# Kernel optimization log

Hardware: AMD Instinct MI355X
Metric: run time of the kernel (lower is better)

The kernel has to match this reference:

```python
import math
import jax, jax.numpy as jnp
from jax import lax

D_MODEL = 1024
BATCH = 2
SEQ = 8192
DEPTH = 4

N_MIXERS = 3
D_FF = 2816
LN_EPS = 1e-5
DEEPNORM_ALPHA = (2 * DEPTH) ** 0.25
DEEPNORM_BETA = (8 * DEPTH) ** -0.25
MACARON_WEIGHT = 0.5

SSM_EXPAND = 2
SSM_D_INNER = SSM_EXPAND * D_MODEL
SSM_HEAD_DIM = 64
SSM_HEADS = SSM_D_INNER // SSM_HEAD_DIM
SSM_GROUPS = 4
SSM_HEADS_PER_GROUP = SSM_HEADS // SSM_GROUPS
SSM_D_STATE = 128
SSM_CONV = 4
SSM_CHUNK = 256
SSM_CONV_DIM = SSM_D_INNER + 2 * SSM_GROUPS * SSM_D_STATE
SSM_IN_DIM = 2 * SSM_D_INNER + 2 * SSM_GROUPS * SSM_D_STATE + SSM_HEADS

ATT_HEAD_DIM = 64
FOX_HEADS = D_MODEL // ATT_HEAD_DIM
FOX_Q_BLOCK = 128
MOBA_HEADS = D_MODEL // ATT_HEAD_DIM
MOBA_BLOCK = 256
MOBA_TOPK = 3
MOBA_Q_BLOCK = 32

N_SSM_LAYERS = (DEPTH + 2) // 3
N_FOX_LAYERS = (DEPTH + 1) // 3
N_MOBA_LAYERS = DEPTH // 3


def layer_norm(x, g, b):
    xf = x.astype(jnp.float32)
    mu = jnp.mean(xf, -1, keepdims=True)
    var = jnp.mean(jnp.square(xf - mu), -1, keepdims=True)
    return ((xf - mu) * lax.rsqrt(var + LN_EPS) * g + b).astype(x.dtype)


def swiglu(x, w_gate, w_up, w_down):
    return (jax.nn.silu(x @ w_gate) * (x @ w_up)) @ w_down


def segsum(a):
    T = a.shape[-1]
    cs = jnp.cumsum(a, axis=-1)
    diff = cs[..., :, None] - cs[..., None, :]
    return jnp.where(jnp.tril(jnp.ones((T, T), dtype=bool)), diff, -jnp.inf)


def ssd_chunked(xdt, adt, b, c):
    Bsz, S, G, R, P = xdt.shape
    N = b.shape[-1]
    Q = SSM_CHUNK
    nc = -(-S // Q)
    pad = nc * Q - S
    padseq = lambda t: jnp.pad(t, [(0, 0), (0, pad)] + [(0, 0)] * (t.ndim - 2))
    xdt, adt, b, c = padseq(xdt), padseq(adt), padseq(b), padseq(c)
    xdt = xdt.reshape(Bsz, nc, Q, G, R, P)
    b = b.reshape(Bsz, nc, Q, G, N)
    c = c.reshape(Bsz, nc, Q, G, N)
    a_t = adt.reshape(Bsz, nc, Q, G, R).transpose(0, 1, 3, 4, 2)
    a_cs = jnp.cumsum(a_t, axis=-1)
    decay_in = jnp.exp(segsum(a_t))
    cb = jnp.einsum('bclgn,bcsgn->bcgls', c, b)
    m = cb[:, :, :, None] * decay_in
    y_diag = jnp.einsum('bcgrls,bcsgrp->bclgrp', m, xdt)
    decay_to_end = jnp.exp(a_cs[..., -1:] - a_cs).transpose(0, 1, 4, 2, 3)
    states = jnp.einsum('bcsgn,bcsgrp->bcgrpn', b, xdt * decay_to_end[..., None])
    states = jnp.concatenate([jnp.zeros_like(states[:, :1]), states], axis=1)
    a_last = jnp.pad(a_cs[..., -1].transpose(0, 2, 3, 1), [(0, 0), (0, 0), (0, 0), (1, 0)])
    chunk_decay = jnp.exp(segsum(a_last))
    states = jnp.einsum('bgrzc,bcgrpn->bzgrpn', chunk_decay, states)[:, :-1]
    decay_out = jnp.exp(a_cs).transpose(0, 1, 4, 2, 3)
    y_off = jnp.einsum('bclgn,bcgrpn->bclgrp', c, states) * decay_out[..., None]
    return (y_diag + y_off).reshape(Bsz, nc * Q, G, R, P)[:, :S]


def mamba2_mixer(x, w_in, conv_w, conv_b, dt_bias, a_log, d_skip, norm_w, w_out):
    Bsz, S, _ = x.shape
    G, R, P, N = SSM_GROUPS, SSM_HEADS_PER_GROUP, SSM_HEAD_DIM, SSM_D_STATE
    f32 = jnp.float32
    zxbcdt = x @ w_in
    z, xbc, dt = jnp.split(zxbcdt, [SSM_D_INNER, SSM_D_INNER + SSM_CONV_DIM], axis=-1)
    xbc = lax.conv_general_dilated(
        xbc, conv_w[:, None, :], window_strides=(1,), padding=[(SSM_CONV - 1, 0)],
        dimension_numbers=('NWC', 'WIO', 'NWC'), feature_group_count=SSM_CONV_DIM) + conv_b
    xbc = jax.nn.silu(xbc)
    xs, b_ssm, c_ssm = jnp.split(xbc, [SSM_D_INNER, SSM_D_INNER + G * N], axis=-1)
    dt = jax.nn.softplus(dt.astype(f32) + dt_bias.astype(f32))
    a = -jnp.exp(a_log.astype(f32))
    xh = xs.astype(f32).reshape(Bsz, S, G, R, P)
    bg = b_ssm.astype(f32).reshape(Bsz, S, G, N)
    cg = c_ssm.astype(f32).reshape(Bsz, S, G, N)
    y = ssd_chunked(xh * dt.reshape(Bsz, S, G, R)[..., None], (dt * a).reshape(Bsz, S, G, R), bg, cg)
    y = y + xh * d_skip.astype(f32).reshape(G, R)[:, :, None]
    y = y.reshape(Bsz, S, SSM_D_INNER) * jax.nn.silu(z.astype(f32))
    yg = y.reshape(Bsz, S, G, SSM_D_INNER // G)
    yg = yg * lax.rsqrt(jnp.mean(jnp.square(yg), -1, keepdims=True) + LN_EPS)
    y = yg.reshape(Bsz, S, SSM_D_INNER) * norm_w
    return y.astype(x.dtype) @ w_out


def fox_attention(x, w_in, b_f, w_out):
    Bsz, S, _ = x.shape
    H, Dh, QB = FOX_HEADS, ATT_HEAD_DIM, FOX_Q_BLOCK
    f32 = jnp.float32
    proj = x @ w_in
    q, k, v, f_logit = jnp.split(proj, [H * Dh, 2 * H * Dh, 3 * H * Dh], axis=-1)
    to_heads = lambda t: t.reshape(Bsz, S, H, Dh).transpose(0, 2, 1, 3).astype(f32)
    q, k, v = to_heads(q), to_heads(k), to_heads(v)
    log_f = jax.nn.log_sigmoid(f_logit.astype(f32) + b_f.astype(f32))
    cum = jnp.cumsum(log_f, axis=1).transpose(0, 2, 1)
    scale = Dh ** -0.5
    kpos = jnp.arange(S)

    def block(i):
        start = i * QB
        qb = lax.dynamic_slice_in_dim(q, start, QB, axis=2)
        cq = lax.dynamic_slice_in_dim(cum, start, QB, axis=2)
        logits = jnp.einsum('bhqd,bhkd->bhqk', qb, k) * scale + (cq[..., :, None] - cum[..., None, :])
        qpos = start + jnp.arange(QB)
        logits = jnp.where(kpos[None, :] <= qpos[:, None], logits, -jnp.inf)
        p = jax.nn.softmax(logits, axis=-1)
        return jnp.einsum('bhqk,bhkd->bhqd', p, v)

    o = lax.map(block, jnp.arange(S // QB))
    o = o.transpose(1, 0, 3, 2, 4).reshape(Bsz, S, H * Dh)
    return o.astype(x.dtype) @ w_out


def moba_attention(x, w_in, w_out):
    Bsz, S, _ = x.shape
    H, Dh, L, QB = MOBA_HEADS, ATT_HEAD_DIM, MOBA_BLOCK, MOBA_Q_BLOCK
    f32 = jnp.float32
    proj = x @ w_in
    q, k, v = jnp.split(proj, [H * Dh, 2 * H * Dh], axis=-1)
    to_heads = lambda t: t.reshape(Bsz, S, H, Dh).transpose(0, 2, 1, 3).astype(f32)
    q, k, v = to_heads(q), to_heads(k), to_heads(v)
    nb = -(-S // L)
    pad = nb * L - S
    k_blk = jnp.pad(k, [(0, 0), (0, 0), (0, pad), (0, 0)]).reshape(Bsz, H, nb, L, Dh)
    v_blk = jnp.pad(v, [(0, 0), (0, 0), (0, pad), (0, 0)]).reshape(Bsz, H, nb, L, Dh)
    k_mean = jnp.mean(k_blk, axis=3)
    k_sel_n = min(MOBA_TOPK, nb)
    scale = Dh ** -0.5
    bi = jnp.arange(Bsz)[:, None, None, None]
    hi = jnp.arange(H)[None, :, None, None]
    blk_ids = jnp.arange(nb)

    def chunk(i):
        start = i * QB
        own = start // L
        qc = lax.dynamic_slice_in_dim(q, start, QB, axis=2)
        gate = jnp.einsum('bhqd,bhnd->bhqn', qc, k_mean)
        gate = jnp.where(blk_ids < own, gate, -jnp.inf)
        _, idx = lax.top_k(gate, k_sel_n)
        valid = jnp.arange(k_sel_n) < own
        k_sel = k_blk[bi, hi, idx]
        v_sel = v_blk[bi, hi, idx]
        s_past = jnp.einsum('bhqd,bhqnld->bhqnl', qc, k_sel) * scale
        s_past = jnp.where(valid[:, None], s_past, -jnp.inf).reshape(Bsz, H, QB, k_sel_n * L)
        k_own = lax.dynamic_index_in_dim(k_blk, own, axis=2, keepdims=False)
        v_own = lax.dynamic_index_in_dim(v_blk, own, axis=2, keepdims=False)
        s_own = jnp.einsum('bhqd,bhld->bhql', qc, k_own) * scale
        qpos = start + jnp.arange(QB)
        kpos = own * L + jnp.arange(L)
        s_own = jnp.where(kpos[None, :] <= qpos[:, None], s_own, -jnp.inf)
        p = jax.nn.softmax(jnp.concatenate([s_past, s_own], axis=-1), axis=-1)
        o = jnp.einsum('bhqm,bhqmd->bhqd', p[..., :k_sel_n * L], v_sel.reshape(Bsz, H, QB, k_sel_n * L, Dh))
        return o + jnp.einsum('bhql,bhld->bhqd', p[..., k_sel_n * L:], v_own)

    o = lax.map(chunk, jnp.arange(S // QB))
    o = o.transpose(1, 0, 3, 2, 4).reshape(Bsz, S, H * Dh)
    return o.astype(x.dtype) @ w_out


def setup_inputs(seed: int = 0) -> dict:
    key = jax.random.key(seed)
    ks = jax.random.split(key, 20)
    f32 = jnp.float32
    nrm = lambda k, shape, s: jax.random.normal(k, shape, f32) * s
    x = nrm(ks[0], (BATCH, SEQ, D_MODEL), 1.0)
    ffn_w_gate = nrm(ks[1], (DEPTH, 2, D_MODEL, D_FF), D_MODEL ** -0.5)
    ffn_w_up = nrm(ks[2], (DEPTH, 2, D_MODEL, D_FF), D_MODEL ** -0.5)
    ffn_w_down = nrm(ks[3], (DEPTH, 2, D_FF, D_MODEL), D_FF ** -0.5 * DEEPNORM_BETA)
    ln_g = 1.0 + nrm(ks[4], (DEPTH, 3, D_MODEL), 0.02)
    ln_b = nrm(ks[5], (DEPTH, 3, D_MODEL), 0.02)
    ssm_w_in = nrm(ks[6], (N_SSM_LAYERS, D_MODEL, SSM_IN_DIM), D_MODEL ** -0.5)
    ssm_conv_w = nrm(ks[7], (N_SSM_LAYERS, SSM_CONV, SSM_CONV_DIM), SSM_CONV ** -0.5)
    ssm_conv_b = nrm(ks[8], (N_SSM_LAYERS, SSM_CONV_DIM), 0.02)
    dt0 = jnp.exp(jax.random.uniform(ks[9], (N_SSM_LAYERS, SSM_HEADS), f32, math.log(1e-3), math.log(1e-1)))
    ssm_dt_bias = dt0 + jnp.log(-jnp.expm1(-dt0))
    ssm_a_log = jnp.log(jax.random.uniform(ks[10], (N_SSM_LAYERS, SSM_HEADS), f32, 1.0, 16.0))
    ssm_d = 1.0 + nrm(ks[11], (N_SSM_LAYERS, SSM_HEADS), 0.1)
    ssm_norm_w = 1.0 + nrm(ks[12], (N_SSM_LAYERS, SSM_D_INNER), 0.02)
    ssm_w_out = nrm(ks[13], (N_SSM_LAYERS, SSM_D_INNER, D_MODEL), SSM_D_INNER ** -0.5 * DEEPNORM_BETA)
    fox_w_in = nrm(ks[14], (N_FOX_LAYERS, D_MODEL, 3 * FOX_HEADS * ATT_HEAD_DIM + FOX_HEADS), D_MODEL ** -0.5)
    fox_b_f = jax.random.uniform(ks[15], (N_FOX_LAYERS, FOX_HEADS), f32, 1.0, 6.0)
    fox_w_out = nrm(ks[16], (N_FOX_LAYERS, FOX_HEADS * ATT_HEAD_DIM, D_MODEL), (FOX_HEADS * ATT_HEAD_DIM) ** -0.5 * DEEPNORM_BETA)
    moba_w_in = nrm(ks[17], (N_MOBA_LAYERS, D_MODEL, 3 * MOBA_HEADS * ATT_HEAD_DIM), D_MODEL ** -0.5)
    moba_w_out = nrm(ks[18], (N_MOBA_LAYERS, MOBA_HEADS * ATT_HEAD_DIM, D_MODEL), (MOBA_HEADS * ATT_HEAD_DIM) ** -0.5 * DEEPNORM_BETA)
    return {'x': x, 'ffn_w_gate': ffn_w_gate, 'ffn_w_up': ffn_w_up, 'ffn_w_down': ffn_w_down,
            'ln_g': ln_g, 'ln_b': ln_b,
            'ssm_w_in': ssm_w_in, 'ssm_conv_w': ssm_conv_w, 'ssm_conv_b': ssm_conv_b,
            'ssm_dt_bias': ssm_dt_bias, 'ssm_a_log': ssm_a_log, 'ssm_d': ssm_d,
            'ssm_norm_w': ssm_norm_w, 'ssm_w_out': ssm_w_out,
            'fox_w_in': fox_w_in, 'fox_b_f': fox_b_f, 'fox_w_out': fox_w_out,
            'moba_w_in': moba_w_in, 'moba_w_out': moba_w_out}


# ... rest of the reference not shown
```

## Files before the change

### kernel.hip

```cpp
#include <hip/hip_runtime.h>
#include <hip/hip_cooperative_groups.h>
#include <cstdio>
#include <cstdint>
namespace cg = cooperative_groups;
#ifndef MK_MULTI
#define MK_MULTI 0
#endif
namespace pg8 {
#define PG8_LAS __attribute__((address_space(3)))
typedef unsigned short bf16_t;
typedef short bf16x8 __attribute__((ext_vector_type(8)));
typedef float f32x4 __attribute__((ext_vector_type(4)));
typedef unsigned u32x4 __attribute__((ext_vector_type(4)));
constexpr int BM = 256, BK = 64, HALF = 128, HTB = HALF * BK * 2  , STAGE_BYTES = 8 * HTB, NXCD = 8, WGM = 8;

__host__ __device__ __forceinline__ int lds_byte(int r, int c) { const int st = (r >> 4) * 2 + (c >> 5), rr = r & 15, cc = c & 31, ob = rr * 64 + cc * 2; return st * 1024 + (ob ^ (((ob >> 9) & 1) << 5)); }
__host__ __device__ __forceinline__ void stage_rc(int b, int& R, int& C) { const int st = b / 1024, sb = b % 1024, swz = sb ^ (((sb >> 9) & 1) << 5); R = (st >> 1) * 16 + swz / 64; C = (st & 1) * 32 + (swz % 64) / 2; }
__host__ __device__ __forceinline__ int perm32(int rho) { const int n = rho >> 4, i = rho & 15; return 8 * (i >> 2) + 4 * n + (i & 3); }

struct Unit { int pm, pn; };
struct Gemm { const bf16_t* A; const bf16_t* Bt; int M, N, K; };

struct StaticOrder {
    int nM, nN, nwg, G, c;
    __host__ __device__ void init(int M, int N, int G_, int c_) { nM = M / BM; nN = N / BM; nwg = nM * nN; G = G_; c = c_; }
    __host__ __device__ bool next(int i, Unit& u) const {
        const long L = (long)i * G + c; if (L >= nwg) return false;
        int wgid = (int)L; { const int q = nwg / NXCD, r = nwg % NXCD, xcd = wgid % NXCD, off = wgid / NXCD; wgid = (xcd < r ? xcd * (q + 1) : r * (q + 1) + (xcd - r) * q) + off; }
        const int nig = WGM * nN, gid = wgid / nig, fm = gid * WGM, gsz = (nM - fm) < WGM ? (nM - fm) : WGM;
        u.pm = fm + ((wgid % nig) % gsz); u.pn = (wgid % nig) / gsz; return true;
    }
    __device__ __forceinline__ void a_ready(const Unit&) const {}
    __device__ __forceinline__ void done(const Unit&) const {}
};
template <class Epi, class Sched, bool ALIGN_EPI = false, bool SP2 = false>
__device__ __forceinline__ void gemm_phase(PG8_LAS unsigned char* lds, const Gemm g, const Sched& S, const Epi& E) {
    const int tid = threadIdx.x, wid = __builtin_amdgcn_readfirstlane(tid >> 6), lane = tid & 63, wr = wid >> 2, wc = wid & 3, fr = lane & 15, fq = lane >> 4;
    const int K = g.K, nt = K / BK;
    unsigned voffA[2], voffB[2];
#pragma unroll
    for (int i = 0; i < 2; ++i) { int R, C; stage_rc(tid * 16 + i * 8192, R, C); const int Rb = Epi::PERM ? ((R & ~31) + perm32(R & 31)) : R;
        voffA[i] = (unsigned)(R * K + C) * 2u; voffB[i] = (unsigned)(Rb * K + C) * 2u; }
    const size_t kstep = (size_t)(BK * 2);
    const size_t hstep = (size_t)HALF * K * 2;
    const size_t tstep = 2 * hstep;
    const unsigned ldsw = (unsigned)wid * 1024u;
    const int aoff = lds_byte(wr * 64 + fr, fq * 8), boff = lds_byte(wc * 32 + fr, fq * 8);
#define PG8_SA(b, h) (((b) * 2 + (h)) * HTB)
#define PG8_SB(b, h) ((4 + (b) * 2 + (h)) * HTB)
#define PG8_STAGE(bufoff, gbase, voff) do { _Pragma("unroll") for (int _i = 0; _i < 2; ++_i) \
        __builtin_amdgcn_global_load_lds((const unsigned*)((const char*)(gbase) + (voff)[_i]), (PG8_LAS unsigned*)(lds + (bufoff) + ldsw + _i * 8192), 16, 0, 0); } while (0)
#define PG8_LDA(dst, b, h) do { _Pragma("unroll") for (int m = 0; m < 4; ++m) _Pragma("unroll") for (int k = 0; k < 2; ++k) dst[m][k] = *(const PG8_LAS bf16x8*)(lds + PG8_SA(b, h) + aoff + m * 2048 + k * 1024); } while (0)
#define PG8_LDB(dst, b, h) do { _Pragma("unroll") for (int n = 0; n < 2; ++n) _Pragma("unroll") for (int k = 0; k < 2; ++k) dst[n][k] = *(const PG8_LAS bf16x8*)(lds + PG8_SB(b, h) + boff + n * 2048 + k * 1024); } while (0)
#define PG8_MMA(ai, bj, At, Bt) do { __builtin_amdgcn_s_setprio(1); _Pragma("unroll") for (int m = 0; m < 4; ++m) _Pragma("unroll") for (int n = 0; n < 2; ++n) _Pragma("unroll") for (int k = 0; k < 2; ++k) \
        acc[ai][bj][m][n] = __builtin_amdgcn_mfma_f32_16x16x32_bf16(Bt[n][k], At[m][k], acc[ai][bj][m][n], 0, 0, 0); __builtin_amdgcn_s_setprio(0); } while (0)
#define PG8_WAIT_V(n) asm volatile("s_waitcnt vmcnt(" #n ")" ::: "memory")
#define PG8_WAIT_L(n) asm volatile("s_waitcnt lgkmcnt(" #n ")" ::: "memory")
#define PG8_BAR __builtin_amdgcn_s_barrier()
#define PG8_SCHED __builtin_amdgcn_sched_barrier(0)
    Unit cur, nxt; int ui = 0;
    if (!S.next(0, cur)) return;
    f32x4 acc[2][2][4][2];
#pragma unroll
    for (int a = 0; a < 2; ++a)
#pragma unroll
        for (int b = 0; b < 2; ++b)
#pragma unroll
            for (int m = 0; m < 4; ++m)
#pragma unroll
                for (int n = 0; n < 2; ++n) acc[a][b][m][n] = (f32x4){0.f, 0.f, 0.f, 0.f};
    bf16x8 At[4][2], B0[2][2], B1[2][2];
    const char* cA = (const char*)g.A + (size_t)cur.pm * tstep; const char* cB = (const char*)g.Bt + (size_t)cur.pn * tstep;
    S.a_ready(cur);
    if constexpr (SP2) {
        PG8_STAGE(PG8_SB(0, 0), cB, voffB); PG8_STAGE(PG8_SB(0, 1), cB + hstep, voffB); PG8_STAGE(PG8_SA(0, 0), cA, voffA); PG8_STAGE(PG8_SA(0, 1), cA + hstep, voffA);
        if (wr == 1) PG8_BAR;
        PG8_WAIT_V(2); PG8_BAR;
        PG8_STAGE(PG8_SB(1, 0), cB + kstep, voffB); PG8_STAGE(PG8_SA(1, 0), cA + kstep, voffA); PG8_STAGE(PG8_SB(1, 1), cB + hstep + kstep, voffB);
        PG8_WAIT_V(6); PG8_BAR;
    } else {
        PG8_STAGE(PG8_SB(0, 0), cB, voffB); PG8_STAGE(PG8_SA(0, 0), cA, voffA); PG8_STAGE(PG8_SB(0, 1), cB + hstep, voffB); PG8_STAGE(PG8_SA(0, 1), cA + hstep, voffA);
        if (wr == 1) PG8_BAR;
        PG8_WAIT_V(4); PG8_BAR;
        PG8_STAGE(PG8_SB(1, 0), cB + kstep, voffB); PG8_STAGE(PG8_SA(1, 0), cA + kstep, voffA); PG8_STAGE(PG8_SB(1, 1), cB + hstep + kstep, voffB);
        PG8_WAIT_V(6); PG8_BAR;
    }
    for (;;) {
        const bool has_next = S.next(ui + 1, nxt);
        const char* nA = has_next ? (const char*)g.A + (size_t)nxt.pm * tstep : cA; const char* nB = has_next ? (const char*)g.Bt + (size_t)nxt.pn * tstep : cB;
        for (int t = 0; t < nt; t += 2) {
            const bool last = (t == nt - 2);
            const char* a1 = cA + (size_t)(t + 1) * kstep;
            const char* a2 = last ? nA : cA + (size_t)(t + 2) * kstep; const char* b2 = last ? nB : cB + (size_t)(t + 2) * kstep;
            const char* a3 = a2 + kstep; const char* b3 = b2 + kstep;
            if (last && has_next) S.a_ready(nxt);
            if constexpr (SP2) {
            PG8_LDB(B0, 0, 0); PG8_LDB(B1, 0, 1); PG8_SCHED; PG8_LDA(At, 0, 0); PG8_STAGE(PG8_SA(1, 1), a1 + hstep, voffA);
            PG8_WAIT_V(8); PG8_WAIT_L(0); PG8_BAR; PG8_MMA(0, 0, At, B0); PG8_MMA(0, 1, At, B1); PG8_BAR; PG8_SCHED;
            PG8_LDA(At, 0, 1); PG8_STAGE(PG8_SB(0, 0), b2, voffB); PG8_STAGE(PG8_SB(0, 1), b2 + hstep, voffB); PG8_STAGE(PG8_SA(0, 0), a2, voffA);
            PG8_WAIT_V(8); PG8_WAIT_L(0); PG8_BAR; PG8_MMA(1, 0, At, B0); PG8_MMA(1, 1, At, B1); PG8_BAR; PG8_SCHED;
            PG8_LDB(B0, 1, 0); PG8_LDB(B1, 1, 1); PG8_SCHED; PG8_LDA(At, 1, 0); PG8_STAGE(PG8_SA(0, 1), a2 + hstep, voffA);
            PG8_WAIT_V(8); PG8_WAIT_L(0); PG8_BAR; PG8_MMA(0, 0, At, B0); PG8_MMA(0, 1, At, B1); PG8_BAR; PG8_SCHED;
            PG8_LDA(At, 1, 1); PG8_STAGE(PG8_SB(1, 0), b3, voffB); PG8_STAGE(PG8_SB(1, 1), b3 + hstep, voffB); PG8_STAGE(PG8_SA(1, 0), a3, voffA);
            PG8_WAIT_V(8); PG8_WAIT_L(0); PG8_BAR; PG8_MMA(1, 0, At, B0); PG8_MMA(1, 1, At, B1); PG8_BAR; PG8_SCHED;
            } else {
            PG8_LDB(B0, 0, 0); PG8_SCHED; PG8_LDA(At, 0, 0); PG8_STAGE(PG8_SA(1, 1), a1 + hstep, voffA);
            PG8_WAIT_L(8); PG8_BAR; PG8_WAIT_L(0); PG8_MMA(0, 0, At, B0); PG8_BAR; PG8_SCHED;
            PG8_LDB(B1, 0, 1); PG8_STAGE(PG8_SB(0, 0), b2, voffB);
            PG8_BAR; PG8_WAIT_L(0); PG8_MMA(0, 1, At, B1); PG8_BAR;
            PG8_LDA(At, 0, 1); PG8_STAGE(PG8_SA(0, 0), a2, voffA);
            PG8_BAR; PG8_WAIT_L(0); PG8_MMA(1, 0, At, B0); PG8_BAR; PG8_SCHED;
            PG8_STAGE(PG8_SB(0, 1), b2 + hstep, voffB);
            PG8_WAIT_V(6); PG8_BAR; PG8_MMA(1, 1, At, B1); PG8_BAR;
            PG8_LDB(B0, 1, 0); PG8_SCHED; PG8_LDA(At, 1, 0); PG8_STAGE(PG8_SA(0, 1), a2 + hstep, voffA);
            PG8_WAIT_L(8); PG8_BAR; PG8_WAIT_L(0); PG8_MMA(0, 0, At, B0); PG8_BAR; PG8_SCHED;
            PG8_LDB(B1, 1, 1); PG8_STAGE(PG8_SB(1, 0), b3, voffB);
            PG8_BAR; PG8_WAIT_L(0); PG8_MMA(0, 1, At, B1); PG8_BAR;
            PG8_LDA(At, 1, 1); PG8_STAGE(PG8_SA(1, 0), a3, voffA);
            PG8_BAR; PG8_WAIT_L(0); PG8_MMA(1, 0, At, B0); PG8_BAR; PG8_SCHED;
            PG8_STAGE(PG8_SB(1, 1), b3 + hstep, voffB);
            PG8_WAIT_V(6); PG8_BAR; PG8_MMA(1, 1, At, B1); PG8_BAR;
            }
        }
        if constexpr (ALIGN_EPI) { if (wr == 0) PG8_BAR; }
        if constexpr (!Epi::AFTER_DRAIN) { E(acc, cur, wr, wc, fr, fq); S.done(cur); }
        if (!has_next) break;
#pragma unroll
        for (int a = 0; a < 2; ++a)
#pragma unroll
            for (int b = 0; b < 2; ++b)
#pragma unroll
                for (int m = 0; m < 4; ++m)
#pragma unroll
                    for (int n = 0; n < 2; ++n) acc[a][b][m][n] = (f32x4){0.f, 0.f, 0.f, 0.f};
        cur = nxt; cA = nA; cB = nB; ++ui;
        if constexpr (ALIGN_EPI) { if (wr == 1) PG8_BAR; }
    }
    PG8_WAIT_V(0);
    if constexpr (!ALIGN_EPI) { if (wr == 0) PG8_BAR; }
    PG8_BAR;
    if constexpr (Epi::AFTER_DRAIN) { E.fused(acc, cur, wr, wc, fr, fq, lds, wid, lane); S.done(cur); }
#undef PG8_SA
#undef PG8_SB
#undef PG8_STAGE
#undef PG8_LDA
#undef PG8_LDB
#undef PG8_MMA
#undef PG8_WAIT_V
#undef PG8_WAIT_L
#undef PG8_BAR
#undef PG8_SCHED
}
}

#define LAS __attribute__((address_space(3)))
typedef unsigned short bf16;
typedef float f32x4 __attribute__((ext_vector_type(4)));
typedef float f32x16 __attribute__((ext_vector_type(16)));
typedef short bf16x8 __attribute__((ext_vector_type(8)));
typedef unsigned u32x4 __attribute__((ext_vector_type(4)));
typedef unsigned u32x2 __attribute__((ext_vector_type(2)));
typedef float f32x2_t __attribute__((ext_vector_type(2)));
typedef __bf16 bf16x2_t __attribute__((ext_vector_type(2)));

constexpr int SEQ = 8192, MTOK = 16384, DM = 1024, DFF = 2816;
constexpr float ALPHA = 1.6817928305074290f;
constexpr float LOG2E = 1.4426950408889634f;
constexpr float QSCALE = 0.125f * LOG2E;
constexpr float LN_EPS = 1e-5f;
constexpr size_t MiB = 1u << 20;
constexpr size_t WS_WGU0 = 0, WS_WD0 = 11 * MiB, WS_WGU1 = 33 * MiB / 2, WS_WD1 = 55 * MiB / 2, WS_WIN = 33 * MiB, WS_WOUT = 87 * MiB / 2;
constexpr size_t WS_H16 = 48 * MiB, WS_BM = 48 * MiB, WS_CM = 64 * MiB;
constexpr size_t WS_Z = 80 * MiB, WS_Q = 80 * MiB, WS_K = 112 * MiB, WS_ACT = 80 * MiB;
constexpr size_t WS_XBC = 144 * MiB, WS_ST = 144 * MiB, WS_SIN = 208 * MiB, WS_VT = 144 * MiB, WS_O = 176 * MiB;
constexpr size_t WS_XT = 240 * MiB, WS_Y = 240 * MiB, WS_BT = 304 * MiB, WS_YD = 320 * MiB;
constexpr size_t WS_DT = 384 * MiB, WS_ACS = 386 * MiB, WS_LF = 388 * MiB, WS_CUM = 389 * MiB, WS_KM = 390 * MiB, WS_END = 392 * MiB;
constexpr int LDS_BYTES = 147456;

__device__ __forceinline__ unsigned pk2(float lo, float hi) { f32x2_t v = {lo, hi}; bf16x2_t b = __builtin_convertvector(v, bf16x2_t); return __builtin_bit_cast(unsigned, b); }
__device__ __forceinline__ float bflo(unsigned x) { return __uint_as_float(x << 16); }
__device__ __forceinline__ float bfhi(unsigned x) { return __uint_as_float(x & 0xffff0000u); }
__device__ __forceinline__ float siluf(float v) { return v / (1.f + __expf(-v)); }
__device__ __forceinline__ int crow(int r, int hi) { return (r & 3) + 8 * (r >> 2) + 4 * hi; }
__device__ __forceinline__ float wave_sum(float v) {
#pragma unroll
    for (int o = 1; o < 64; o <<= 1) v += __shfl_xor(v, o);
    return v;
}

struct Args {
    const float *x, *wg, *wu, *wd, *lng, *lnb, *ssm_win, *ssm_cw, *ssm_cb, *ssm_dtb, *ssm_alog, *ssm_d, *ssm_nw, *ssm_wout,
        *fox_win, *fox_bf, *fox_wout, *moba_win, *moba_wout;
    float* out; unsigned char* ws; int ph_lo, ph_hi;
};

struct Epi {
    static constexpr bool PERM = false, AFTER_DRAIN = false;
    int mode; float w;
    float* out; unsigned char* ws; const float* bias;
    __device__ __forceinline__ void operator()(const pg8::f32x4 (&acc)[2][2][4][2], const pg8::Unit& u, int wr, int wc, int fr, int fq) const {
        const int row0 = u.pm * 256 + wr * 64 + fr;
        const int bb = u.pm >> 5;
        if (mode == 0) {
            const int colh = u.pn * 128 + wc * 32 + 4 * fq;
#pragma unroll
            for (int ai = 0; ai < 2; ++ai)
#pragma unroll
                for (int m = 0; m < 4; ++m) {
                    bf16* rp = (bf16*)(ws + WS_ACT) + (size_t)(row0 + ai * 128 + m * 16) * DFF + colh;
#pragma unroll
                    for (int n = 0; n < 2; ++n) {
                        const f32x4 g = acc[ai][0][m][n], uu = acc[ai][1][m][n];
                        u32x2 v; v.x = pk2(siluf(g[0]) * uu[0], siluf(g[1]) * uu[1]); v.y = pk2(siluf(g[2]) * uu[2], siluf(g[3]) * uu[3]);
                        *(u32x2*)(rp + 16 * n) = v;
                    }
                    asm volatile("" ::: "memory");
                }
        } else if (mode == 1) {
            const int col0 = u.pn * 256 + wc * 32 + 4 * fq;
#pragma unroll
            for (int ai = 0; ai < 2; ++ai)
#pragma unroll
                for (int m = 0; m < 4; ++m) {
                    float* rp = out + (size_t)(row0 + ai * 128 + m * 16) * DM + col0;
#pragma unroll
                    for (int bj = 0; bj < 2; ++bj)
#pragma unroll
                        for (int n = 0; n < 2; ++n) {
                            f32x4* p = (f32x4*)(rp + bj * 128 + 16 * n);
                            const f32x4 v = *p; *p = v * ALPHA + acc[ai][bj][m][n] * w;
                        }
                    asm volatile("" ::: "memory");
                }
        } else if (mode == 2) {
            if (u.pn < 20) {
                bf16* base; int ld, colt;
                if (u.pn < 8) { base = (bf16*)(ws + WS_Z); ld = 2048; colt = u.pn * 256; } else { base = (bf16*)(ws + WS_XBC); ld = 3072; colt = (u.pn - 8) * 256; }
                const int col0 = colt + wc * 32 + 4 * fq;
#pragma unroll
                for (int ai = 0; ai < 2; ++ai)
#pragma unroll
                    for (int m = 0; m < 4; ++m) {
                        bf16* rp = base + (size_t)(row0 + ai * 128 + m * 16) * ld + col0;
#pragma unroll
                        for (int bj = 0; bj < 2; ++bj)
#pragma unroll
                            for (int n = 0; n < 2; ++n) {
                                const f32x4 a = acc[ai][bj][m][n]; u32x2 v; v.x = pk2(a[0], a[1]); v.y = pk2(a[2], a[3]);
                                *(u32x2*)(rp + bj * 128 + 16 * n) = v;
                            }
                        asm volatile("" ::: "memory");
                    }
            } else if (wc == 0) {
#pragma unroll
                for (int n = 0; n < 2; ++n) {
                    const int hd = 16 * n + 4 * fq;
#pragma unroll
                    for (int j = 0; j < 4; ++j) {
                        const float bsv = bias[hd + j];
                        float* dp = (float*)(ws + WS_DT) + (size_t)(bb * 32 + hd + j) * SEQ;
#pragma unroll
                        for (int ai = 0; ai < 2; ++ai)
#pragma unroll
                            for (int m = 0; m < 4; ++m) {
                                const int s = (row0 + ai * 128 + m * 16) & (SEQ - 1);
                                const float xv = acc[ai][0][m][n][j] + bsv;
                                dp[s] = xv > 20.f ? xv : log1pf(__expf(xv));
                            }
                    }
                }
            }
        } else {
            if (u.pn < 8) {
                bf16* base = (bf16*)(ws + (u.pn < 4 ? WS_Q : WS_K)); const float sc = u.pn < 4 ? QSCALE : 1.f;
                const int col0 = (u.pn & 3) * 256 + wc * 32 + 4 * fq;
#pragma unroll
                for (int ai = 0; ai < 2; ++ai)
#pragma unroll
                    for (int m = 0; m < 4; ++m) {
                        bf16* rp = base + (size_t)(row0 + ai * 128 + m * 16) * DM + col0;
#pragma unroll
                        for (int bj = 0; bj < 2; ++bj)
#pragma unroll
                            for (int n = 0; n < 2; ++n) {
                                const f32x4 a = acc[ai][bj][m][n] * sc; u32x2 v; v.x = pk2(a[0], a[1]); v.y = pk2(a[2], a[3]);
                                *(u32x2*)(rp + bj * 128 + 16 * n) = v;
                            }
                        asm volatile("" ::: "memory");
                    }
            } else if (u.pn < 12) {
#pragma unroll
                for (int bj = 0; bj < 2; ++bj)
#pragma unroll
                    for (int n = 0; n < 2; ++n) {
                        const int c = (u.pn - 8) * 256 + bj * 128 + wc * 32 + 16 * n + 4 * fq;
#pragma unroll
                        for (int j = 0; j < 4; ++j) {
                            bf16* vp = (bf16*)(ws + WS_VT) + (size_t)((bb * 16 + ((c + j) >> 6)) * 64 + ((c + j) & 63)) * SEQ;
#pragma unroll
                            for (int ai = 0; ai < 2; ++ai)
#pragma unroll
                                for (int m = 0; m < 4; ++m) {
                                    const int s = (row0 + ai * 128 + m * 16) & (SEQ - 1);
                                    vp[s] = (bf16)(pk2(acc[ai][bj][m][n][j], 0.f) & 0xffffu);
                                }
                        }
                    }
            } else if (wc == 0 && fq < 4) {
#pragma unroll
                for (int j = 0; j < 4; ++j) {
                    const int hd = 4 * fq + j; const float bsv = bias[hd];
                    float* dp = (float*)(ws + WS_LF) + (size_t)(bb * 16 + hd) * SEQ;
#pragma unroll
                    for (int ai = 0; ai < 2; ++ai)
#pragma unroll
                        for (int m = 0; m < 4; ++m) {
                            const int s = (row0 + ai * 128 + m * 16) & (SEQ - 1);
                            const float xv = acc[ai][0][m][0][j] + bsv;
                            dp[s] = xv >= 0.f ? -log1pf(__expf(-xv)) : xv - log1pf(__expf(xv));
                        }
                }
            }
        }
    }
};

struct EpiRes {
    static constexpr bool PERM = false, AFTER_DRAIN = false;
// ... 378 lines not shown
        const int qb = (ui == 0) ? sx : (ui == 1) ? 15 - sx : (ui == 2) ? 16 + sx : 31 - sx;
        const int b = bh >> 4, h = bh & 15;
        const int q0 = qb * 256, qw = q0 + wid * 32, q = qw + r32;
        __syncthreads();
        bf16x8 qf[4];
#pragma unroll
        for (int d0 = 0; d0 < 4; ++d0) qf[d0] = *(const bf16x8*)(Q + (size_t)(b * SEQ + q) * DM + h * 64 + 16 * d0 + 8 * hi);
        unsigned selmask = 0xffffffffu;
        if (!FOX) {
            *(LAS f32x4*)(lds + L_KM + tid * 16) = *(const f32x4*)(KM + (size_t)bh * 2048 + tid * 4);
            if (tid == 0) *(LAS unsigned*)(lds + L_UM) = 0u;
            __syncthreads();
            float qv[32];
#pragma unroll
            for (int d0 = 0; d0 < 4; ++d0) { const u32x4 t = __builtin_bit_cast(u32x4, qf[d0]);
                qv[d0 * 8 + 0] = bflo(t.x); qv[d0 * 8 + 1] = bfhi(t.x); qv[d0 * 8 + 2] = bflo(t.y); qv[d0 * 8 + 3] = bfhi(t.y);
                qv[d0 * 8 + 4] = bflo(t.z); qv[d0 * 8 + 5] = bfhi(t.z); qv[d0 * 8 + 6] = bflo(t.w); qv[d0 * 8 + 7] = bfhi(t.w); }
            float v1 = NEG, v2 = NEG, v3 = NEG; int i1 = -1, i2 = -1, i3 = -1;
            for (int j = 0; j < qb; ++j) {
                float part = 0.f;
#pragma unroll
                for (int d0 = 0; d0 < 4; ++d0) {
                    const f32x4 k0 = *(LAS f32x4*)(lds + L_KM + (j * 64 + 16 * d0 + 8 * hi) * 4), k1 = *(LAS f32x4*)(lds + L_KM + (j * 64 + 16 * d0 + 8 * hi + 4) * 4);
                    part += qv[d0 * 8 + 0] * k0[0] + qv[d0 * 8 + 1] * k0[1] + qv[d0 * 8 + 2] * k0[2] + qv[d0 * 8 + 3] * k0[3]
                          + qv[d0 * 8 + 4] * k1[0] + qv[d0 * 8 + 5] * k1[1] + qv[d0 * 8 + 6] * k1[2] + qv[d0 * 8 + 7] * k1[3];
                }
                const float gsc = part + __shfl_xor(part, 32);
                if (gsc > v1) { v3 = v2; i3 = i2; v2 = v1; i2 = i1; v1 = gsc; i1 = j; }
                else if (gsc > v2) { v3 = v2; i3 = i2; v2 = gsc; i2 = j; }
                else if (gsc > v3) { v3 = gsc; i3 = j; }
            }
            selmask = (i1 >= 0 ? (1u << i1) : 0u) | (i2 >= 0 ? (1u << i2) : 0u) | (i3 >= 0 ? (1u << i3) : 0u);
            __hip_atomic_fetch_or((LAS unsigned*)(lds + L_UM), selmask, __ATOMIC_RELAXED, __HIP_MEMORY_SCOPE_WORKGROUP);
            __syncthreads();
        }
        if (tid == 0) {
            unsigned um = FOX ? ((qb == 0) ? 0u : (0xffffffffu >> (32 - qb))) : *(LAS unsigned*)(lds + L_UM);
            um |= (1u << qb);
            int n = 0;
            for (int j = 0; j <= qb; ++j) if ((um >> j) & 1u) { *(LAS int*)(lds + L_BL + 4 + 4 * n) = j; ++n; }
            *(LAS int*)(lds + L_BL) = n;
        }
        __syncthreads();
        const int NTT = 4 * *(LAS int*)(lds + L_BL);
        float cq = 0.f;
        if (FOX) cq = CUM[(size_t)bh * SEQ + q];
        float m = NEG, lsum = 0.f;
        f32x16 o[2]; o[0] = f32x16{}; o[1] = f32x16{};
        const int srow = tid >> 3, spc = tid & 7;
        const bf16* kg = K + (size_t)(b * SEQ + srow) * DM + h * 64 + spc * 8;
        const bf16* vg = VT + (size_t)(bh * 64 + srow) * SEQ + spc * 8;
        const float* cg_ = CUM + (size_t)bh * SEQ + (tid & 63);
        u32x4 kreg, vreg; float creg = 0.f;
        {
            const int blk = *(LAS int*)(lds + L_BL + 4); const int k0 = blk * 256;
            kreg = *(const u32x4*)(kg + (size_t)k0 * DM); vreg = *(const u32x4*)(vg + k0);
            if (FOX && tid < 64) creg = cg_[k0];
            *(LAS u32x4*)(lds + L_K + srow * 144 + spc * 16) = kreg; *(LAS u32x4*)(lds + L_V + srow * 144 + spc * 16) = vreg;
            if (FOX && tid < 64) *(LAS float*)(lds + L_CK + tid * 4) = creg;
        }
        __syncthreads();
        for (int ti = 0; ti < NTT; ++ti) {
            const int cur = ti & 1;
            const int blk = *(LAS int*)(lds + L_BL + 4 + 4 * (ti >> 2)); const int k0 = blk * 256 + (ti & 3) * 64;
            const bool more = ti + 1 < NTT;
            if (more) {
                const int nblk = *(LAS int*)(lds + L_BL + 4 + 4 * ((ti + 1) >> 2)); const int nk0 = nblk * 256 + ((ti + 1) & 3) * 64;
                kreg = *(const u32x4*)(kg + (size_t)nk0 * DM); vreg = *(const u32x4*)(vg + nk0);
                if (FOX && tid < 64) creg = cg_[nk0];
            }
            const bool isown = (blk == qb);
            bool active;
            if (isown) active = (k0 <= qw + 31);
            else active = FOX ? true : (__ballot((selmask >> blk) & 1u) != 0ull);
            if (active) {
                const LAS unsigned char* kb = lds + L_K + cur * 9216; const LAS unsigned char* vb = lds + L_V + cur * 9216;
                f32x16 s0 = f32x16{}, s1 = f32x16{};
#pragma unroll
                for (int d0 = 0; d0 < 4; ++d0) {
                    const bf16x8 kf0 = *(const LAS bf16x8*)(kb + r32 * 144 + (16 * d0 + 8 * hi) * 2);
                    const bf16x8 kf1 = *(const LAS bf16x8*)(kb + (32 + r32) * 144 + (16 * d0 + 8 * hi) * 2);
                    s0 = __builtin_amdgcn_mfma_f32_32x32x16_bf16(kf0, qf[d0], s0, 0, 0, 0);
                    s1 = __builtin_amdgcn_mfma_f32_32x32x16_bf16(kf1, qf[d0], s1, 0, 0, 0);
                }
                if (FOX) {
                    const LAS unsigned char* cb = lds + L_CK + cur * 256;
#pragma unroll
                    for (int i = 0; i < 4; ++i) {
                        const f32x4 c0 = *(const LAS f32x4*)(cb + (8 * i + 4 * hi) * 4), c1 = *(const LAS f32x4*)(cb + (32 + 8 * i + 4 * hi) * 4);
#pragma unroll
                        for (int t = 0; t < 4; ++t) { s0[4 * i + t] += cq - c0[t]; s1[4 * i + t] += cq - c1[t]; }
                    }
                }
                if (isown) {
#pragma unroll
                    for (int r = 0; r < 16; ++r) { const int key = k0 + crow(r, hi); if (key > q) s0[r] = NEG; if (key + 32 > q) s1[r] = NEG; }
                } else if (!FOX) {
                    if (!((selmask >> blk) & 1u)) {
#pragma unroll
                        for (int r = 0; r < 16; ++r) { s0[r] = NEG; s1[r] = NEG; }
                    }
                }
                float mx = fmaxf(s0[0], s1[0]);
#pragma unroll
                for (int r = 1; r < 16; ++r) mx = fmaxf(mx, fmaxf(s0[r], s1[r]));
                mx = fmaxf(mx, __shfl_xor(mx, 32));
                const float mnew = fmaxf(m, mx);
                const float msafe = (mnew == NEG) ? 0.f : mnew;
                const float f = __builtin_amdgcn_exp2f(m - msafe);
                m = mnew;
                float ps = 0.f;
#pragma unroll
                for (int r = 0; r < 16; ++r) { s0[r] = __builtin_amdgcn_exp2f(s0[r] - msafe); s1[r] = __builtin_amdgcn_exp2f(s1[r] - msafe); ps += s0[r] + s1[r]; }
                lsum = lsum * f + ps;
#pragma unroll
                for (int r = 0; r < 16; ++r) { o[0][r] *= f; o[1][r] *= f; }
#pragma unroll
                for (int kt = 0; kt < 2; ++kt)
#pragma unroll
                    for (int ks = 0; ks < 2; ++ks) {
                        u32x4 pw;
                        if (kt == 0) { pw.x = pk2(s0[8 * ks], s0[8 * ks + 1]); pw.y = pk2(s0[8 * ks + 2], s0[8 * ks + 3]); pw.z = pk2(s0[8 * ks + 4], s0[8 * ks + 5]); pw.w = pk2(s0[8 * ks + 6], s0[8 * ks + 7]); }
                        else { pw.x = pk2(s1[8 * ks], s1[8 * ks + 1]); pw.y = pk2(s1[8 * ks + 2], s1[8 * ks + 3]); pw.z = pk2(s1[8 * ks + 4], s1[8 * ks + 5]); pw.w = pk2(s1[8 * ks + 6], s1[8 * ks + 7]); }
                        const bf16x8 pf = __builtin_bit_cast(bf16x8, pw);
#pragma unroll
                        for (int d0 = 0; d0 < 2; ++d0) {
                            const LAS unsigned char* vp = vb + (32 * d0 + r32) * 144 + (32 * kt + 16 * ks + 4 * hi) * 2;
                            const u32x2 xa = *(const LAS u32x2*)vp, xb = *(const LAS u32x2*)(vp + 16);
                            const bf16x8 vf = __builtin_bit_cast(bf16x8, (u32x4){xa.x, xa.y, xb.x, xb.y});
                            o[d0] = __builtin_amdgcn_mfma_f32_32x32x16_bf16(vf, pf, o[d0], 0, 0, 0);
                        }
                    }
            }
            if (more) {
                const int nb = cur ^ 1;
                *(LAS u32x4*)(lds + L_K + nb * 9216 + srow * 144 + spc * 16) = kreg; *(LAS u32x4*)(lds + L_V + nb * 9216 + srow * 144 + spc * 16) = vreg;
                if (FOX && tid < 64) *(LAS float*)(lds + L_CK + nb * 256 + tid * 4) = creg;
            }
            __syncthreads();
        }
        lsum += __shfl_xor(lsum, 32);
        const float inv = 1.f / lsum;
        bf16* op = O + (size_t)(b * SEQ + q) * DM + h * 64;
#pragma unroll
        for (int d0 = 0; d0 < 2; ++d0)
#pragma unroll
            for (int i = 0; i < 4; ++i) {
                u32x2 p; p.x = pk2(o[d0][4 * i] * inv, o[d0][4 * i + 1] * inv); p.y = pk2(o[d0][4 * i + 2] * inv, o[d0][4 * i + 3] * inv);
                *(u32x2*)(op + 32 * d0 + 8 * i + 4 * hi) = p;
            }
    }
}

enum { OP_INIT = 0, OP_FFN_UP, OP_FFN_DOWN, OP_LN, OP_SSM_IN, OP_CONV, OP_DIAG, OP_SCAN, OP_YOFF, OP_MIX_OUT, OP_ATT_IN, OP_AUX, OP_ATTN };
constexpr int N_PHASES = 49;

__global__ void __launch_bounds__(512, 2) fwd_mega(Args a) {
    extern __shared__ __attribute__((aligned(16))) unsigned char smem[];
    LAS unsigned char* lds = (LAS unsigned char*)smem;
    cg::grid_group grid = cg::this_grid();
    const int tid0 = threadIdx.x;
    const int G0 = gridDim.x, bid0 = blockIdx.x;
    for (int ph = a.ph_lo; ph < a.ph_hi; ++ph) {
        int tid = tid0, G = G0, bid = bid0; unsigned char* ws = a.ws;
        asm volatile("" : "+v"(tid)); asm volatile("" : "+s"(G), "+s"(bid), "+s"(ws));
        const int lane = tid & 63, wid = __builtin_amdgcn_readfirstlane(tid >> 6);
        const int gw = bid * 8 + wid, NGW = G * 8;
        int L = 0, op = OP_INIT, sub = 0;
        if (ph > 0) {
            int p = ph - 1;
            if (p >= 35) { L = 3; p -= 35; } else if (p >= 24) { L = 2; p -= 24; } else if (p >= 13) { L = 1; p -= 13; } else L = 0;
            const bool ssm = (L % 3) == 0;
            const int nmix = ssm ? 7 : 5;
            if (p < 3) { op = p == 0 ? OP_FFN_UP : p == 1 ? OP_FFN_DOWN : OP_LN; sub = 0; }
            else if (p < 3 + nmix) {
                const int q = p - 3;
                if (ssm) { op = q == 0 ? OP_SSM_IN : q == 1 ? OP_CONV : q == 2 ? OP_DIAG : q == 3 ? OP_SCAN : q == 4 ? OP_YOFF : q == 5 ? OP_MIX_OUT : OP_LN; }
                else { op = q == 0 ? OP_ATT_IN : q == 1 ? OP_AUX : q == 2 ? OP_ATTN : q == 3 ? OP_MIX_OUT : OP_LN; }
                sub = 1;
            } else { const int q = p - 3 - nmix; op = q == 0 ? OP_FFN_UP : q == 1 ? OP_FFN_DOWN : OP_LN; sub = (op == OP_LN) ? 2 : 1; }
        }
        const int kind = L % 3, jj = L / 3;
        const bool is_gemm = (op == OP_FFN_UP || op == OP_FFN_DOWN || op == OP_SSM_IN || op == OP_MIX_OUT || op == OP_ATT_IN);
        if (is_gemm) {
            pg8::Gemm g; Epi E; E.mode = 0; E.w = 1.f; E.out = a.out; E.ws = ws; E.bias = nullptr;
            g.M = MTOK; int kc = 0;
            if (op == OP_FFN_UP) { g.A = (const bf16*)(ws + WS_H16); g.Bt = (const bf16*)(ws + (sub ? WS_WGU1 : WS_WGU0)); g.N = 5632; E.mode = 0; }
            else if (op == OP_FFN_DOWN) { g.A = (const bf16*)(ws + WS_ACT); g.Bt = (const bf16*)(ws + (sub ? WS_WD1 : WS_WD0)); g.N = DM; kc = 1; E.mode = 1; E.w = 0.5f; }
            else if (op == OP_SSM_IN) { g.A = (const bf16*)(ws + WS_H16); g.Bt = (const bf16*)(ws + WS_WIN); g.N = 5376; E.mode = 2; E.bias = a.ssm_dtb + jj * 32; }
            else if (op == OP_ATT_IN) { g.A = (const bf16*)(ws + WS_H16); g.Bt = (const bf16*)(ws + WS_WIN); g.N = kind == 1 ? 3328 : 3072; E.mode = 3; E.bias = a.fox_bf + jj * 16; }
            else { g.Bt = (const bf16*)(ws + WS_WOUT); g.N = DM; E.mode = 1; E.w = 1.f;
                   if (kind == 0) { g.A = (const bf16*)(ws + WS_Y); kc = 2; } else { g.A = (const bf16*)(ws + WS_O); } }
            pg8::StaticOrder S; S.init(g.M, g.N, G, bid);
            if (kc == 0) { g.K = DM; pg8::gemm_phase<Epi, pg8::StaticOrder, true, true>(lds, g, S, E); }
            else { EpiRes E1; E1.w = E.w; E1.out = a.out; if (kc == 1) { g.K = DFF; pg8::gemm_phase<EpiRes, pg8::StaticOrder, true, true>(lds, g, S, E1); } else { g.K = 2048; pg8::gemm_phase<EpiRes, pg8::StaticOrder, true, true>(lds, g, S, E1); } }
        } else if (op == OP_INIT) {
            convert_layer(a, 0, lds, gw, NGW, wid, lane);
            const f32x4* xs = (const f32x4*)a.x; f32x4* od = (f32x4*)a.out; u32x2* hd = (u32x2*)(ws + WS_H16);
            for (int i = bid * 512 + tid; i < MTOK * DM / 4; i += G * 512) { const f32x4 v = xs[i]; od[i] = v; u32x2 p; p.x = pk2(v[0], v[1]); p.y = pk2(v[2], v[3]); hd[i] = p; }
        } else if (op == OP_LN) {
            ln_pass(a.out, (bf16*)(ws + WS_H16), a.lng + (size_t)(L * 3 + sub) * DM, a.lnb + (size_t)(L * 3 + sub) * DM, gw, NGW, lane);
            if (sub == 2 && L < 3) convert_layer(a, L + 1, lds, gw, NGW, wid, lane);
        } else if (op == OP_CONV) { conv_phase(a, jj, bid, G, tid, wid, lane);
        } else if (op == OP_DIAG) { ssd_diag_phase(a, jj, lds, bid, G, tid, wid, lane);
        } else if (op == OP_SCAN) { ssd_scan_phase(a, bid, G, tid);
        } else if (op == OP_YOFF) { ssd_out_phase(a, bid, G, tid, wid, lane);
        } else if (op == OP_AUX) { if (kind == 1) fox_cum_phase(a, lds, bid, G, tid, wid, lane); else moba_kmean_phase(a, bid, G, tid);
        } else if (op == OP_ATTN) { if (kind == 1) attn_phase<true>(a, lds, bid, G, tid, wid, lane); else attn_phase<false>(a, lds, bid, G, tid, wid, lane); }
        if (ph + 1 < a.ph_hi) grid.sync();
    }
}

extern "C" void kernel_launch(void* const* d_in, const int* in_sizes, int n_in, void* d_out, int out_size, void* d_ws, size_t ws_size, hipStream_t stream) {
    static int grid = 0;
    if (grid == 0) {
        if (n_in != 19 || out_size != MTOK * DM || ws_size < WS_END) { fprintf(stderr, "kernel_launch: unexpected shapes (n_in %d out %d ws %zu)\n", n_in, out_size, ws_size); grid = -1; return; }
        int dev = 0, cus = 0, per_cu = 0;
        hipGetDevice(&dev); hipDeviceGetAttribute(&cus, hipDeviceAttributeMultiprocessorCount, dev);
        if (hipFuncSetAttribute((const void*)fwd_mega, hipFuncAttributeMaxDynamicSharedMemorySize, LDS_BYTES) != hipSuccess) { fprintf(stderr, "kernel_launch: hipFuncSetAttribute failed\n"); grid = -1; return; }
        hipOccupancyMaxActiveBlocksPerMultiprocessor(&per_cu, (const void*)fwd_mega, 512, LDS_BYTES);
        (void)hipGetLastError();
        if (cus != 256 || per_cu < 1) fprintf(stderr, "kernel_launch: note: cus %d per_cu %d (built for 256 x 1)\n", cus, per_cu);
        grid = 256;
    }
    if (grid < 0) return;
    Args a{};
    a.x = (const float*)d_in[0]; a.wg = (const float*)d_in[1]; a.wu = (const float*)d_in[2]; a.wd = (const float*)d_in[3]; a.lng = (const float*)d_in[4]; a.lnb = (const float*)d_in[5];
    a.ssm_win = (const float*)d_in[6]; a.ssm_cw = (const float*)d_in[7]; a.ssm_cb = (const float*)d_in[8]; a.ssm_dtb = (const float*)d_in[9]; a.ssm_alog = (const float*)d_in[10];
    a.ssm_d = (const float*)d_in[11]; a.ssm_nw = (const float*)d_in[12]; a.ssm_wout = (const float*)d_in[13]; a.fox_win = (const float*)d_in[14]; a.fox_bf = (const float*)d_in[15];
    a.fox_wout = (const float*)d_in[16]; a.moba_win = (const float*)d_in[17]; a.moba_wout = (const float*)d_in[18];
    a.out = (float*)d_out; a.ws = (unsigned char*)d_ws;
#if MK_MULTI
    for (int ph = 0; ph < N_PHASES; ++ph) { a.ph_lo = ph; a.ph_hi = ph + 1; hipLaunchKernelGGL(fwd_mega, dim3(grid), dim3(512), LDS_BYTES, stream, a); }
#else
    a.ph_lo = 0; a.ph_hi = N_PHASES;
    void* args[] = {&a};
    hipError_t e = hipLaunchCooperativeKernel((const void*)fwd_mega, dim3(grid), dim3(512), args, LDS_BYTES, stream);
    if (e != hipSuccess) fprintf(stderr, "cooperative launch failed: %s\n", hipGetErrorString(e));
#endif
}
```

Before: 7.434 ms.

## Replace cooperative grid.sync with hierarchical per-XCD atomic barrier

Swaps the cooperative-groups grid barrier between phases for a custom two-level barrier: workgroups first arrive on a per-XCD counter, then one leader per XCD arrives on a global counter, with generation counters and a spin timeout. The first phase boundary still uses grid.sync so the per-XCD membership counts can be discovered. Kernel arguments are re-read from the kernarg segment each phase to reduce register pressure. The aim is to cut the cross-die atomic traffic of the 48 grid-wide barriers. It adds a memset of the control region on every launch and carries a risk of subtle memory-ordering or hang bugs.

```diff
diff --git a/kernel.hip b/kernel.hip
--- a/kernel.hip
+++ b/kernel.hip
@@ -174,6 +174,8 @@
 constexpr size_t WS_Z = 80 * MiB, WS_Q = 80 * MiB, WS_K = 112 * MiB, WS_ACT = 80 * MiB;
 constexpr size_t WS_XBC = 144 * MiB, WS_ST = 144 * MiB, WS_SIN = 208 * MiB, WS_VT = 144 * MiB, WS_O = 176 * MiB;
 constexpr size_t WS_XT = 240 * MiB, WS_Y = 240 * MiB, WS_BT = 304 * MiB, WS_YD = 320 * MiB;
+constexpr size_t WS_CTL = 391 * MiB, CTL_BYTES = 65536;
+constexpr int L_XBST = 147392;
 constexpr size_t WS_DT = 384 * MiB, WS_ACS = 386 * MiB, WS_LF = 388 * MiB, WS_CUM = 389 * MiB, WS_KM = 390 * MiB, WS_END = 392 * MiB;
 constexpr int LDS_BYTES = 147456;
 
@@ -858,23 +860,99 @@
     }
 }
 
+#define XB_TMO      128
+#define XB_XCNT(j)  (256  + 64 * (j))
+#define XB_XSUB(j)  (1280 + 64 * (j))
+#define XB_XGEN(j)  (2304 + 64 * (j))
+#define XB_TOP      3328
+#define XB_TOPGEN   3392
+#define XCD_BAR_WORDS 3456
+#define XB_SPIN_CAP (1u << 18)
+
+__device__ __forceinline__ unsigned xb_ld(unsigned* p)              { return __hip_atomic_load(p, __ATOMIC_RELAXED, __HIP_MEMORY_SCOPE_AGENT); }
+__device__ __forceinline__ unsigned xb_add(unsigned* p, unsigned v) { return __hip_atomic_fetch_add(p, v, __ATOMIC_RELAXED, __HIP_MEMORY_SCOPE_AGENT); }
+__device__ __forceinline__ unsigned xb_xcc_id() { return (unsigned)__builtin_amdgcn_s_getreg((3 << 11) | 20) & 0xFu; }
+#define XB_SPIN(cond, bar) do { unsigned _sp = 0; while (cond) { __builtin_amdgcn_s_sleep(1); \
+    if ((++_sp & 255u) == 0u) { if (xb_ld(&(bar)[XB_TMO])) break; if (_sp > XB_SPIN_CAP) { atomicAdd(&(bar)[XB_TMO], 1u); break; } } } } while (0)
+
+struct XcdBarrier {
+    unsigned* bar; unsigned x;
+    volatile LAS unsigned* st;
+};
+
+__device__ __forceinline__ XcdBarrier xcd_barrier_post(unsigned* bar, volatile LAS unsigned* st) {
+    XcdBarrier b; b.bar = bar; b.x = xb_xcc_id(); b.st = st;
+    if (threadIdx.x == 0) (void)xb_add(&bar[XB_XCNT(b.x)], 1u);
+    return b;
+}
+__device__ __forceinline__ void xcd_barrier_complete(unsigned* bar, unsigned x, unsigned& nloc, unsigned& nx) {
+    const unsigned G = gridDim.x * gridDim.y * gridDim.z;
+    unsigned sum, cnt, mine, sp = 0u;
+    for (;;) {
+        sum = 0u; cnt = 0u; mine = 0u;
+#pragma unroll
+        for (unsigned j = 0; j < 16; ++j) { const unsigned c = xb_ld(&bar[XB_XCNT(j)]); sum += c; cnt += (c > 0u) ? 1u : 0u; mine = (j == x) ? c : mine; }
+        if (sum == G) break;
+        __builtin_amdgcn_s_sleep(1);
+        if ((++sp & 255u) == 0u) { if (xb_ld(&bar[XB_TMO])) break; if (sp > XB_SPIN_CAP) { atomicAdd(&bar[XB_TMO], 1u); break; } }
+    }
+    nloc = mine > 0u ? mine : 1u; nx = cnt > 0u ? cnt : 1u;
+}
+
+__device__ __forceinline__ void xcd_barrier(const XcdBarrier& b) {
+    asm volatile("s_waitcnt vmcnt(0)" ::: "memory");
+    __syncthreads();
+    if (threadIdx.x == 0) {
+        unsigned* bar = b.bar;
+        __builtin_amdgcn_s_waitcnt(0);
+        unsigned nloc = b.st[0], nx = b.st[1];
+        if (nloc == 0u) { xcd_barrier_complete(bar, b.x, nloc, nx); b.st[0] = nloc; b.st[1] = nx; }
+        const unsigned old = xb_add(&bar[XB_XSUB(b.x)], 1u);
+        const unsigned gen = old / nloc;
+        if (old + 1u == (gen + 1u) * nloc) {
+            __builtin_amdgcn_fence(__ATOMIC_RELEASE, "agent");
+            asm volatile("s_waitcnt vmcnt(0)" ::: "memory");
+            const unsigned og = xb_add(&bar[XB_TOP], 1u);
+            const unsigned tg = og / nx;
+            if (og + 1u == (tg + 1u) * nx) xb_add(&bar[XB_TOPGEN], 1u);
+            else XB_SPIN(xb_ld(&bar[XB_TOPGEN]) == tg, bar);
+            __builtin_amdgcn_fence(__ATOMIC_ACQUIRE, "agent");
+            xb_add(&bar[XB_XGEN(b.x)], 1u);
+            asm volatile("s_waitcnt vmcnt(0)" ::: "memory");
+        } else {
+            XB_SPIN(xb_ld(&bar[XB_XGEN(b.x)]) == gen, bar);
+            __builtin_amdgcn_fence(__ATOMIC_ACQUIRE, "agent");
+            asm volatile("s_waitcnt vmcnt(0)" ::: "memory");
+        }
+    }
+    __syncthreads();
+}
 enum { OP_INIT = 0, OP_FFN_UP, OP_FFN_DOWN, OP_LN, OP_SSM_IN, OP_CONV, OP_DIAG, OP_SCAN, OP_YOFF, OP_MIX_OUT, OP_ATT_IN, OP_AUX, OP_ATTN };
+#ifdef PROBE_PH
+constexpr int N_PHASES = 50;
+#else
 constexpr int N_PHASES = 49;
-
-__global__ void __launch_bounds__(512, 2) fwd_mega(Args a) {
+#endif
+
+__global__ void __launch_bounds__(512, 2) fwd_mega(Args a_) {
     extern __shared__ __attribute__((aligned(16))) unsigned char smem[];
     LAS unsigned char* lds = (LAS unsigned char*)smem;
     cg::grid_group grid = cg::this_grid();
     const int tid0 = threadIdx.x;
     const int G0 = gridDim.x, bid0 = blockIdx.x;
-    for (int ph = a.ph_lo; ph < a.ph_hi; ++ph) {
-        int tid = tid0, G = G0, bid = bid0; unsigned char* ws = a.ws;
-        asm volatile("" : "+v"(tid)); asm volatile("" : "+s"(G), "+s"(bid), "+s"(ws));
-        const int lane = tid & 63, wid = __builtin_amdgcn_readfirstlane(tid >> 6);
-        const int gw = bid * 8 + wid, NGW = G * 8;
+    const int ph_lo = a_.ph_lo, ph_hi = a_.ph_hi;
+    if (tid0 < 2) *(LAS unsigned*)(lds + L_XBST + 4 * tid0) = 0u;
+    __syncthreads();
+    XcdBarrier xbar; xbar.bar = (unsigned*)(a_.ws + WS_CTL); xbar.x = 0; xbar.st = nullptr;
+    if (ph_hi - ph_lo > 1) xbar = xcd_barrier_post((unsigned*)(a_.ws + WS_CTL), (volatile LAS unsigned*)(lds + L_XBST));
+    for (int ph = ph_lo; ph < ph_hi; ++ph) {
         int L = 0, op = OP_INIT, sub = 0;
-        if (ph > 0) {
-            int p = ph - 1;
+        int phx = ph;
+#ifdef PROBE_PH
+        if (ph > PROBE_PH) phx = ph - 1;
+#endif
+        if (phx > 0) {
+            int p = phx - 1;
             if (p >= 35) { L = 3; p -= 35; } else if (p >= 24) { L = 2; p -= 24; } else if (p >= 13) { L = 1; p -= 13; } else L = 0;
             const bool ssm = (L % 3) == 0;
             const int nmix = ssm ? 7 : 5;
@@ -887,6 +965,18 @@
             } else { const int q = p - 3 - nmix; op = q == 0 ? OP_FFN_UP : q == 1 ? OP_FFN_DOWN : OP_LN; sub = (op == OP_LN) ? 2 : 1; }
         }
         const int kind = L % 3, jj = L / 3;
+        {
+        const __attribute__((address_space(4))) Args* ap = (const __attribute__((address_space(4))) Args*)__builtin_amdgcn_kernarg_segment_ptr();
+        asm volatile("" : "+s"(ap));
+#if defined(__HIP_DEVICE_COMPILE__)
+        const Args a = *ap;
+#else
+        const Args a = a_;
+#endif
+        int tid = tid0, G = G0, bid = bid0; unsigned char* ws = a.ws;
+        asm volatile("" : "+v"(tid)); asm volatile("" : "+s"(G), "+s"(bid), "+s"(ws));
+        const int lane = tid & 63, wid = __builtin_amdgcn_readfirstlane(tid >> 6);
+        const int gw = bid * 8 + wid, NGW = G * 8;
         const bool is_gemm = (op == OP_FFN_UP || op == OP_FFN_DOWN || op == OP_SSM_IN || op == OP_MIX_OUT || op == OP_ATT_IN);
         if (is_gemm) {
             pg8::Gemm g; Epi E; E.mode = 0; E.w = 1.f; E.out = a.out; E.ws = ws; E.bias = nullptr;
@@ -913,7 +1003,8 @@
         } else if (op == OP_YOFF) { ssd_out_phase(a, bid, G, tid, wid, lane);
         } else if (op == OP_AUX) { if (kind == 1) fox_cum_phase(a, lds, bid, G, tid, wid, lane); else moba_kmean_phase(a, bid, G, tid);
         } else if (op == OP_ATTN) { if (kind == 1) attn_phase<true>(a, lds, bid, G, tid, wid, lane); else attn_phase<false>(a, lds, bid, G, tid, wid, lane); }
-        if (ph + 1 < a.ph_hi) grid.sync();
+        }
+        if (ph + 1 < ph_hi) { if (ph == ph_lo) grid.sync(); else xcd_barrier(xbar); }
     }
 }
 
@@ -936,6 +1027,7 @@
     a.ssm_d = (const float*)d_in[11]; a.ssm_nw = (const float*)d_in[12]; a.ssm_wout = (const float*)d_in[13]; a.fox_win = (const float*)d_in[14]; a.fox_bf = (const float*)d_in[15];
     a.fox_wout = (const float*)d_in[16]; a.moba_win = (const float*)d_in[17]; a.moba_wout = (const float*)d_in[18];
     a.out = (float*)d_out; a.ws = (unsigned char*)d_ws;
+    if (hipMemsetAsync((char*)d_ws + WS_CTL, 0, CTL_BYTES, stream) != hipSuccess) { fprintf(stderr, "kernel_launch: memset failed\n"); return; }
 #if MK_MULTI
     for (int ph = 0; ph < N_PHASES; ++ph) { a.ph_lo = ph; a.ph_hi = ph + 1; hipLaunchKernelGGL(fwd_mega, dim3(grid), dim3(512), LDS_BYTES, stream, a); }
 #else
```

New measurement: 6.591 ms. 11.3% less time.
